# Kernel optimization log

Hardware: AMD Instinct MI355X
Metric: run time of the kernel (lower is better)

Reference implementation:

```python
import math
import jax, jax.numpy as jnp
from jax import lax

D_MODEL = 1024
BATCH = 8
SEQ = 2048
DEPTH = 1
DEC_BATCH = 128
DEC_SEQ = 8
PAST_LEN = 16384

D_FF = 2816
POOL_WINDOWS = (2, 4, 8, 16)
N_POOL_GROUPS = 4
POOL_WIDTH = D_MODEL
POOL_GROUP = POOL_WIDTH // N_POOL_GROUPS
POOL_HIST = 16 - 1
SSD_EXPAND = 2
D_INNER = SSD_EXPAND * D_MODEL
SSD_HEAD_DIM = 64
N_SSD_HEADS = D_INNER // SSD_HEAD_DIM
N_SSD_GROUPS = 4
HEADS_PER_GROUP = N_SSD_HEADS // N_SSD_GROUPS
D_STATE = 128
CONV_WIDTH = 4
BC_DIM = N_SSD_GROUPS * D_STATE
CONV_DIM = D_INNER + 2 * BC_DIM
CHUNK = 128
N_BRANCHES = 2
IN_PROJ_DIM = POOL_WIDTH + D_INNER + CONV_DIM + N_SSD_HEADS + N_BRANCHES * D_MODEL
EPS = 1e-6


def rmsnorm(x, g):
    xf = x.astype(jnp.float32)
    y = xf * lax.rsqrt(jnp.mean(xf * xf, axis=-1, keepdims=True) + EPS)
    return (y * g.astype(jnp.float32)).astype(x.dtype)


def swiglu(x, w_in, w_out):
    gu = x @ w_in
    g, u = gu[..., :D_FF], gu[..., D_FF:]
    return (jax.nn.silu(g) * u) @ w_out


def pool_mix(u_ext, T, out_pos0, w_group, scale):
    Bsz = u_ext.shape[0]
    f32 = jnp.float32
    uf = u_ext.astype(f32)
    cs = jnp.concatenate([jnp.zeros((Bsz, 1, POOL_WIDTH), f32), jnp.cumsum(uf, axis=1)], axis=1)
    pos = out_pos0 + jnp.arange(T)
    means = []
    for gi, w in enumerate(POOL_WINDOWS):
        c0, c1 = gi * POOL_GROUP, (gi + 1) * POOL_GROUP
        s = cs[:, POOL_HIST + 1:, c0:c1] - cs[:, POOL_HIST + 1 - w:POOL_HIST + 1 - w + T, c0:c1]
        cnt = jnp.minimum(pos + 1, w).astype(f32)
        means.append(s / cnt[None, :, None])
    d = jnp.concatenate(means, axis=-1) - uf[:, POOL_HIST:]
    d = d.astype(u_ext.dtype).reshape(Bsz, T, N_POOL_GROUPS, POOL_GROUP)
    y = jnp.einsum('btgc,gcd->btgd', d, w_group).reshape(Bsz, T, POOL_WIDTH)
    return y * scale


def causal_conv(xbc, hist, w, b):
    T = xbc.shape[1]
    xp = jnp.concatenate([hist, xbc], axis=1)
    y = b + xp[:, 0:T] * w[0]
    for k in range(1, CONV_WIDTH):
        y = y + xp[:, k:k + T] * w[k]
    return jax.nn.silu(y), xp[:, -(CONV_WIDTH - 1):]


def ssd_scan(x, dt, A, bm, cm, h0):
    f32 = jnp.float32
    Bsz, T = x.shape[0], x.shape[1]
    L = min(CHUNK, T)
    pad = (-T) % L
    if pad:
        padf = lambda a: jnp.pad(a, [(0, 0), (0, pad)] + [(0, 0)] * (a.ndim - 2))
        x, dt, bm, cm = padf(x), padf(dt), padf(bm), padf(cm)
    Tp = T + pad
    nc = Tp // L
    G, R, P, N = N_SSD_GROUPS, HEADS_PER_GROUP, SSD_HEAD_DIM, D_STATE
    xr = x.astype(f32).reshape(Bsz, nc, L, G, R, P)
    dtr = dt.astype(f32).reshape(Bsz, nc, L, G, R)
    br = bm.astype(f32).reshape(Bsz, nc, L, G, N)
    cr = cm.astype(f32).reshape(Bsz, nc, L, G, N)
    a_cs = jnp.cumsum(dtr * A.reshape(G, R), axis=2)
    xdt = xr * dtr[..., None]
    acs_t = jnp.moveaxis(a_cs, 2, -1)
    causal = jnp.tril(jnp.ones((L, L), dtype=bool))
    seg = jnp.where(causal, acs_t[..., :, None] - acs_t[..., None, :], -jnp.inf)
    decay = jnp.exp(seg)
    cb = jnp.einsum('bclgn,bcsgn->bcgls', cr, br)
    y_diag = jnp.einsum('bcgrls,bcsgrp->bclgrp', cb[:, :, :, None] * decay, xdt)
    decay_end = jnp.exp(a_cs[:, :, -1:] - a_cs)
    st = jnp.einsum('bclgn,bclgr,bclgrp->bcgrpn', br, decay_end, xdt)
    chunk_decay = jnp.exp(a_cs[:, :, -1])

    def step(h, inp):
        s_c, d_c = inp
        return h * d_c[..., None, None] + s_c, h

    h_last, h_prev = lax.scan(step, h0.astype(f32).reshape(Bsz, G, R, P, N),
                              (jnp.moveaxis(st, 1, 0), jnp.moveaxis(chunk_decay, 1, 0)))
    h_prev = jnp.moveaxis(h_prev, 0, 1)
    y_off = jnp.einsum('bclgn,bcgrpn,bclgr->bclgrp', cr, h_prev, jnp.exp(a_cs))
    y = (y_diag + y_off).reshape(Bsz, Tp, N_SSD_HEADS, P)[:, :T]
    return y, h_last.reshape(Bsz, N_SSD_HEADS, P, N)


def token_mixing(hn, pool_hist, out_pos0, conv_hist, ssm_h0, w_in, pool_w_group, pool_scale,
                 pool_w_out, conv_w, conv_b, dt_bias, a_log, d_skip, ssd_norm, ssd_w_out, w_o):
    f32 = jnp.float32
    Bsz, T, _ = hn.shape
    proj = hn @ w_in
    s1 = POOL_WIDTH
    s2 = s1 + D_INNER
    s3 = s2 + CONV_DIM
    s4 = s3 + N_SSD_HEADS
    u, z, xbc, dt_raw, gate_logits = (proj[..., :s1], proj[..., s1:s2], proj[..., s2:s3],
                                      proj[..., s3:s4], proj[..., s4:])
    u_ext = jnp.concatenate([pool_hist.astype(u.dtype), u], axis=1)
    branch_pool = pool_mix(u_ext, T, out_pos0, pool_w_group, pool_scale) @ pool_w_out
    new_pool = u_ext[:, -POOL_HIST:]
    xbc_c, new_conv = causal_conv(xbc, conv_hist.astype(xbc.dtype), conv_w, conv_b)
    xs = xbc_c[..., :D_INNER].reshape(Bsz, T, N_SSD_HEADS, SSD_HEAD_DIM)
    bm = xbc_c[..., D_INNER:D_INNER + BC_DIM].reshape(Bsz, T, N_SSD_GROUPS, D_STATE)
    cm = xbc_c[..., D_INNER + BC_DIM:].reshape(Bsz, T, N_SSD_GROUPS, D_STATE)
    dt = jax.nn.softplus(dt_raw.astype(f32) + dt_bias.astype(f32))
    A = -jnp.exp(a_log.astype(f32))
    y, new_ssm = ssd_scan(xs, dt, A, bm, cm, ssm_h0)
    y = y + d_skip.astype(f32)[:, None] * xs.astype(f32)
    yg = (y.reshape(Bsz, T, D_INNER) * jax.nn.silu(z.astype(f32)))
    yg = yg.reshape(Bsz, T, N_SSD_GROUPS, D_INNER // N_SSD_GROUPS)
    yg = yg * lax.rsqrt(jnp.mean(yg * yg, axis=-1, keepdims=True) + EPS)
    y = (yg.reshape(Bsz, T, D_INNER) * ssd_norm.astype(f32)).astype(hn.dtype)
    branch_ssd = y @ ssd_w_out
    gates = jax.nn.sigmoid(gate_logits.astype(f32)).reshape(Bsz, T, N_BRANCHES, D_MODEL)
    merged = (gates[:, :, 0] * branch_pool.astype(f32) + gates[:, :, 1] * branch_ssd.astype(f32)).astype(hn.dtype)
    return merged @ w_o, new_pool, new_conv, new_ssm


def setup_inputs(seed: int = 0) -> dict:
    key = jax.random.key(seed)
    ks = iter(jax.random.split(key, 32))
    nrm = lambda shape, scale: scale * jax.random.normal(next(ks), shape, jnp.float32)
    gain = lambda shape: 1.0 + nrm(shape, 0.05)
    Lr = DEPTH
    x_prompt = nrm((BATCH, SEQ, D_MODEL), 1.0)
    x_sample = nrm((DEC_BATCH, DEC_SEQ, D_MODEL), 1.0)
    state_pool = nrm((Lr, DEC_BATCH, POOL_HIST, POOL_WIDTH), 1.0)
    state_conv = nrm((Lr, DEC_BATCH, CONV_WIDTH - 1, CONV_DIM), 1.0)
    state_ssm = nrm((Lr, DEC_BATCH, N_SSD_HEADS, SSD_HEAD_DIM, D_STATE), 0.5)
    norm_ffn1 = gain((Lr, D_MODEL))
    ffn1_w_in = nrm((Lr, D_MODEL, 2 * D_FF), D_MODEL ** -0.5)
    ffn1_w_out = nrm((Lr, D_FF, D_MODEL), D_FF ** -0.5)
    norm_mix = gain((Lr, D_MODEL))
    w_in = nrm((Lr, D_MODEL, IN_PROJ_DIM), D_MODEL ** -0.5)
    pool_w_group = nrm((Lr, N_POOL_GROUPS, POOL_GROUP, POOL_GROUP), POOL_GROUP ** -0.5)
    pool_scale = gain((Lr, POOL_WIDTH))
    pool_w_out = nrm((Lr, POOL_WIDTH, D_MODEL), POOL_WIDTH ** -0.5)
    conv_w = nrm((Lr, CONV_WIDTH, CONV_DIM), CONV_WIDTH ** -0.5)
    conv_b = nrm((Lr, CONV_DIM), 0.02)
    dt0 = jnp.exp(jax.random.uniform(next(ks), (Lr, N_SSD_HEADS), jnp.float32,
                                     minval=math.log(1e-3), maxval=math.log(1e-1)))
    dt_bias = dt0 + jnp.log(-jnp.expm1(-dt0))
    a_log = jnp.log(jax.random.uniform(next(ks), (Lr, N_SSD_HEADS), jnp.float32, minval=1.0, maxval=16.0))
    d_skip = gain((Lr, N_SSD_HEADS))
    ssd_norm = gain((Lr, D_INNER))
    ssd_w_out = nrm((Lr, D_INNER, D_MODEL), D_INNER ** -0.5)
    w_o = nrm((Lr, D_MODEL, D_MODEL), D_MODEL ** -0.5)
    norm_ffn2 = gain((Lr, D_MODEL))
    ffn2_w_in = nrm((Lr, D_MODEL, 2 * D_FF), D_MODEL ** -0.5)
    ffn2_w_out = nrm((Lr, D_FF, D_MODEL), D_FF ** -0.5)
    norm_final = gain((D_MODEL,))
    return {'x_prompt': x_prompt, 'x_sample': x_sample, 'state_pool': state_pool,
            'state_conv': state_conv, 'state_ssm': state_ssm, 'norm_ffn1': norm_ffn1,
            'ffn1_w_in': ffn1_w_in, 'ffn1_w_out': ffn1_w_out, 'norm_mix': norm_mix, 'w_in': w_in,
            'pool_w_group': pool_w_group, 'pool_scale': pool_scale, 'pool_w_out': pool_w_out,
            'conv_w': conv_w, 'conv_b': conv_b, 'dt_bias': dt_bias, 'a_log': a_log,
            'd_skip': d_skip, 'ssd_norm': ssd_norm, 'ssd_w_out': ssd_w_out, 'w_o': w_o,
            'norm_ffn2': norm_ffn2, 'ffn2_w_in': ffn2_w_in, 'ffn2_w_out': ffn2_w_out,
            'norm_final': norm_final}


def reference(x_prompt, x_sample, state_pool, state_conv, state_ssm, norm_ffn1, ffn1_w_in,
              ffn1_w_out, norm_mix, w_in, pool_w_group, pool_scale, pool_w_out, conv_w, conv_b,
              dt_bias, a_log, d_skip, ssd_norm, ssd_w_out, w_o, norm_ffn2, ffn2_w_in,
              ffn2_w_out, norm_final):
    def layer(x, pool_hist, out_pos0, conv_hist, h0, l):
        x = x + 0.5 * swiglu(rmsnorm(x, norm_ffn1[l]), ffn1_w_in[l], ffn1_w_out[l])
        mix, new_pool, new_conv, new_ssm = token_mixing(
            rmsnorm(x, norm_mix[l]), pool_hist, out_pos0, conv_hist, h0, w_in[l], pool_w_group[l],
            pool_scale[l], pool_w_out[l], conv_w[l], conv_b[l], dt_bias[l], a_log[l], d_skip[l],
            ssd_norm[l], ssd_w_out[l], w_o[l])
        x = x + mix
        x = x + 0.5 * swiglu(rmsnorm(x, norm_ffn2[l]), ffn2_w_in[l], ffn2_w_out[l])
        return x, new_pool, new_conv, new_ssm

    xp, xs = x_prompt, x_sample
    pp, cp, sp, ps, cs, ss = [], [], [], [], [], []
    for l in range(DEPTH):
        xp, a, b, c = layer(xp, jnp.zeros((BATCH, POOL_HIST, POOL_WIDTH), xp.dtype), 0,
                            jnp.zeros((BATCH, CONV_WIDTH - 1, CONV_DIM), xp.dtype),
                            jnp.zeros((BATCH, N_SSD_HEADS, SSD_HEAD_DIM, D_STATE), jnp.float32), l)
        pp.append(a); cp.append(b); sp.append(c)
        xs, d, e, f = layer(xs, state_pool[l], PAST_LEN, state_conv[l], state_ssm[l], l)
        ps.append(d); cs.append(e); ss.append(f)
    y_prompt = rmsnorm(xp, norm_final)
    y_sample = rmsnorm(xs, norm_final)
    return (y_prompt, y_sample, jnp.stack(pp), jnp.stack(cp), jnp.stack(sp),
            jnp.stack(ps), jnp.stack(cs), jnp.stack(ss))
```

## Files before the change

### kernel.hip

```cpp
#include <hip/hip_runtime.h>
#include <cstdio>
#include <cstdint>
namespace pg8 {
#define PG8_LAS __attribute__((address_space(3)))
typedef unsigned short bf16_t;
typedef short bf16x8 __attribute__((ext_vector_type(8)));
typedef float f32x4 __attribute__((ext_vector_type(4)));
typedef unsigned u32x4 __attribute__((ext_vector_type(4)));
constexpr int BM = 256, BK = 64, HALF = 128, HTB = HALF * BK * 2  , STAGE_BYTES = 8 * HTB, NXCD = 8, WGM = 8;

__host__ __device__ __forceinline__ int lds_byte(int r, int c) { const int st = (r >> 4) * 2 + (c >> 5), rr = r & 15, cc = c & 31, ob = rr * 64 + cc * 2; return st * 1024 + (ob ^ (((ob >> 9) & 1) << 5)); }
__host__ __device__ __forceinline__ void stage_rc(int b, int& R, int& C) { const int st = b / 1024, sb = b % 1024, swz = sb ^ (((sb >> 9) & 1) << 5); R = (st >> 1) * 16 + swz / 64; C = (st & 1) * 32 + (swz % 64) / 2; }
__host__ __device__ __forceinline__ int perm32(int rho) { const int n = rho >> 4, i = rho & 15; return 8 * (i >> 2) + 4 * n + (i & 3); }

struct Unit { int pm, pn; };
struct Gemm { const bf16_t* A; const bf16_t* Bt; int M, N, K, lda, ldb, a_pn_off; };

struct StaticOrder {
    int nM, nN, nwg, G, c;
    __host__ __device__ void init(int M, int N, int G_, int c_) { nM = M / BM; nN = N / BM; nwg = nM * nN; G = G_; c = c_; }
    __host__ __device__ bool next(int i, Unit& u) const {
        const long L = (long)i * G + c; if (L >= nwg) return false;
        int wgid = (int)L; { const int q = nwg / NXCD, r = nwg % NXCD, xcd = wgid % NXCD, off = wgid / NXCD; wgid = (xcd < r ? xcd * (q + 1) : r * (q + 1) + (xcd - r) * q) + off; }
        const int nig = WGM * nN, gid = wgid / nig, fm = gid * WGM, gsz = (nM - fm) < WGM ? (nM - fm) : WGM;
// ... 237 lines not shown
                for (int m = 0; m < 4; ++m)
#pragma unroll
                    for (int n = 0; n < 2; ++n) acc[a][b][m][n] = (f32x4){0.f, 0.f, 0.f, 0.f};
        cur = nxt; cA = nA; cB = nB; ++ui;
        if constexpr (ALIGN_EPI) { if (wr == 1) PG8_BAR; }
    }
    PG8_WAIT_V(0);
    if constexpr (!ALIGN_EPI) { if (wr == 0) PG8_BAR; }
    PG8_BAR;
    if constexpr (Epi::AFTER_DRAIN) { E.fused(acc, cur, wr, wc, fr, fq, lds, wid, lane); S.done(cur); }
#undef PG8_SA
#undef PG8_SB
#undef PG8_STAGE
#undef PG8_LDA
#undef PG8_LDB
#undef PG8_MMA
#undef PG8_WAIT_V
#undef PG8_WAIT_L
#undef PG8_BAR
#undef PG8_SCHED
}
}

#include <hip/hip_cooperative_groups.h>
namespace cg = cooperative_groups;
#ifndef ONE_LAUNCH
#define ONE_LAUNCH 1
#endif
#define LAS __attribute__((address_space(3)))
typedef unsigned short bf16;
typedef unsigned u32x4 __attribute__((ext_vector_type(4)));
typedef unsigned u32x2 __attribute__((ext_vector_type(2)));
typedef float f32x4 __attribute__((ext_vector_type(4)));
typedef short bf16x8 __attribute__((ext_vector_type(8)));
constexpr int NWAVES = 8, NTHR = 512;
constexpr int MP = 16384, MS = 1024, M = MP + MS;
constexpr int D = 1024, FF = 2816, NPROJ = 8224, NPROJ_PAD = 8448;
constexpr float EPS = 1e-6f;
constexpr int N_PHASES = 12;
constexpr size_t O_Y = 0, O_PP = 17825792, O_CP = 17948672, O_SP = 18022400, O_PS = 20119552, O_CS = 22085632, O_SS = 23265280, O_END = 56819712;
constexpr size_t MiB = 1u << 20;
constexpr size_t WS_W1A = 0, WS_W1B = 11 * MiB, WS_WIN = WS_W1B + 5632 * 1024, WS_WPG = WS_WIN + (size_t)NPROJ_PAD * 1024 * 2, WS_WPO = WS_WPG + 512 * 1024, WS_WSO = WS_WPO + 2 * MiB,
                 WS_WO = WS_WSO + 4 * MiB, WS_W2A = WS_WO + 2 * MiB, WS_W2B = WS_W2A + 11 * MiB, WS_WEND = WS_W2B + 5632 * 1024;
constexpr size_t SZ1K = (size_t)M * 1024 * 2, SZ2K = 2 * SZ1K, SZ3K = 3 * SZ1K;
constexpr size_t WS_SMALL = 58 * MiB;
constexpr size_t WS_SSQ = WS_SMALL, WS_DT = WS_SSQ + (size_t)M * 16 * 4, WS_SMALL_END = WS_DT + (size_t)M * 32 * 4;
constexpr size_t WS_XB = 62 * MiB;
constexpr size_t WS_RA = WS_XB + SZ1K;
constexpr size_t WS_RB = WS_RA + SZ3K;
constexpr size_t WS_RC = WS_RB + SZ3K;
constexpr size_t WS_RD = WS_RC + SZ1K;
constexpr size_t WS_RE = WS_RD + SZ2K;
constexpr size_t WS_RF = WS_RE + SZ2K;
constexpr size_t WS_END = WS_RF + SZ1K;
static_assert(WS_WEND <= WS_SMALL && WS_SMALL_END <= WS_XB && WS_END <= 512 * MiB, "d_ws map");
constexpr int LDS_BYTES = 158720;

__device__ __forceinline__ unsigned f2bf(float f) { unsigned u = __float_as_uint(f); return (u + 0x7fffu + ((u >> 16) & 1u)) >> 16; }
__device__ __forceinline__ unsigned pk2(float lo, float hi) { return f2bf(lo) | (f2bf(hi) << 16); }
__device__ __forceinline__ float bflo(unsigned w) { return __uint_as_float(w << 16); }
__device__ __forceinline__ float bfhi(unsigned w) { return __uint_as_float(w & 0xffff0000u); }
__device__ __forceinline__ float bf2f(bf16 v) { return __uint_as_float((unsigned)v << 16); }
__device__ __forceinline__ float wave_sum(float v) {
#pragma unroll
    for (int o = 1; o < 64; o <<= 1) v += __shfl_xor(v, o);
    return v;
}
#define LDS_WAIT() asm volatile("s_waitcnt lgkmcnt(0)" ::: "memory")
struct F8 { float v[8]; };
__device__ __forceinline__ F8 unpack8(u32x4 w) { F8 r; r.v[0] = bflo(w.x); r.v[1] = bfhi(w.x); r.v[2] = bflo(w.y); r.v[3] = bfhi(w.y); r.v[4] = bflo(w.z); r.v[5] = bfhi(w.z); r.v[6] = bflo(w.w); r.v[7] = bfhi(w.w); return r; }
__device__ __forceinline__ u32x4 pack8(const F8& a) { u32x4 w; w.x = pk2(a.v[0], a.v[1]); w.y = pk2(a.v[2], a.v[3]); w.z = pk2(a.v[4], a.v[5]); w.w = pk2(a.v[6], a.v[7]); return w; }
__device__ __forceinline__ F8 loadf8(const float* p) { const f32x4 a = *(const f32x4*)p, b = *(const f32x4*)(p + 4); F8 r; r.v[0] = a[0]; r.v[1] = a[1]; r.v[2] = a[2]; r.v[3] = a[3]; r.v[4] = b[0]; r.v[5] = b[1]; r.v[6] = b[2]; r.v[7] = b[3]; return r; }
__device__ __forceinline__ void storef8(float* p, const F8& a) { *(f32x4*)p = (f32x4){a.v[0], a.v[1], a.v[2], a.v[3]}; *(f32x4*)(p + 4) = (f32x4){a.v[4], a.v[5], a.v[6], a.v[7]}; }
__device__ __forceinline__ F8 zero8() { F8 r;
#pragma unroll
    for (int i = 0; i < 8; ++i) r.v[i] = 0.f;
    return r; }

struct Args { const float* in[25]; float* out; unsigned char* ws; int ph_lo, ph_hi; };
enum { I_XP = 0, I_XS, I_SPOOL, I_SCONV, I_SSSM, I_NF1, I_F1IN, I_F1OUT, I_NMIX, I_WIN, I_PWG, I_PSC, I_PWO, I_CW, I_CB, I_DTB, I_ALOG, I_DSKIP, I_SNORM, I_SWO, I_WO, I_NF2, I_F2IN, I_F2OUT, I_NFIN };

__device__ __forceinline__ void p0_item(const float* W, int K, int N, bf16* WT, int row_off, int mode, const float* gain, LAS float* scr, int item, int lane) {
    const int nblk = N / 32, kb = item / nblk, nb = item % nblk, k0 = 64 * kb, n0 = 32 * nb;
#pragma unroll 8
    for (int i = 0; i < 32; ++i) { const int kk = 2 * i + (lane >> 5); const float gk = gain ? gain[k0 + kk] : 1.0f; scr[kk * 33 + (lane & 31)] = W[(size_t)(k0 + kk) * N + n0 + (lane & 31)] * gk; }
    LDS_WAIT(); asm volatile("" ::: "memory");
    int dr = n0;
    if (mode == 1) { if (n0 < FF) dr = (n0 >> 7) * 256 + (n0 & 127); else { const int j = n0 - FF; dr = (j >> 7) * 256 + 128 + (j & 127); } }
    else if (mode == 2) { if (n0 >= 6176) dr = n0 - 32; else if (n0 >= 6144) dr = 8192 + (n0 - 6144); }
    const int c = lane & 7;
#pragma unroll
    for (int j = 0; j < 4; ++j) { const int n = (lane >> 3) + 8 * j; const LAS float* s = scr + (8 * c) * 33 + n;
        u32x4 o; o.x = pk2(s[0 * 33], s[1 * 33]); o.y = pk2(s[2 * 33], s[3 * 33]); o.z = pk2(s[4 * 33], s[5 * 33]); o.w = pk2(s[6 * 33], s[7 * 33]);
        *(u32x4*)(WT + (size_t)(row_off + dr + n) * K + k0 + 8 * c) = o; }
    LDS_WAIT(); asm volatile("" ::: "memory");
}
__device__ __forceinline__ void phase0(const Args& a, LAS unsigned char* lds, int G, int tid) {
    const int lane = tid & 63, wave = __builtin_amdgcn_readfirstlane(tid >> 6);
    LAS float* scr = (LAS float*)(lds + wave * 16384);
    const int gw = blockIdx.x * NWAVES + wave, NGW = G * NWAVES;
    unsigned char* ws = a.ws;
    constexpr int I1A = 16 * 176, I1B = 44 * 32, IIN = 16 * 257, IPG = 4 * 32, IPO = 16 * 32, ISO = 32 * 32, IWO = 16 * 32;
    constexpr int NITEMS = 2 * I1A + 2 * I1B + IIN + IPG + IPO + ISO + IWO;
    for (int it = gw; it < NITEMS; it += NGW) {
        int r = it;
        if (r < I1A) { p0_item(a.in[I_F1IN], D, 2 * FF, (bf16*)(ws + WS_W1A), 0, 1, a.in[I_NF1], scr, r, lane); continue; } r -= I1A;
        if (r < I1A) { p0_item(a.in[I_F2IN], D, 2 * FF, (bf16*)(ws + WS_W2A), 0, 1, a.in[I_NF2], scr, r, lane); continue; } r -= I1A;
        if (r < IIN) { p0_item(a.in[I_WIN], D, NPROJ, (bf16*)(ws + WS_WIN), 0, 2, a.in[I_NMIX], scr, r, lane); continue; } r -= IIN;
        if (r < I1B) { p0_item(a.in[I_F1OUT], FF, D, (bf16*)(ws + WS_W1B), 0, 0, nullptr, scr, r, lane); continue; } r -= I1B;
        if (r < I1B) { p0_item(a.in[I_F2OUT], FF, D, (bf16*)(ws + WS_W2B), 0, 0, nullptr, scr, r, lane); continue; } r -= I1B;
        if (r < IPG) { const int g = r >> 5; p0_item(a.in[I_PWG] + (size_t)g * 65536, 256, 256, (bf16*)(ws + WS_WPG), g * 256, 0, nullptr, scr, r & 31, lane); continue; } r -= IPG;
        if (r < IPO) { p0_item(a.in[I_PWO], D, D, (bf16*)(ws + WS_WPO), 0, 0, a.in[I_PSC], scr, r, lane); continue; } r -= IPO;
        if (r < ISO) { p0_item(a.in[I_SWO], 2048, D, (bf16*)(ws + WS_WSO), 0, 0, a.in[I_SNORM], scr, r, lane); continue; } r -= ISO;
        p0_item(a.in[I_WO], D, D, (bf16*)(ws + WS_WO), 0, 0, nullptr, scr, r, lane);
    }
    { u32x4* z = (u32x4*)(ws + WS_WIN + (size_t)NPROJ * 1024 * 2); const int n16 = (NPROJ_PAD - NPROJ) * 1024 * 2 / 16;
      for (int i = blockIdx.x * NTHR + tid; i < n16; i += G * NTHR) z[i] = (u32x4){0u, 0u, 0u, 0u}; }
    bf16* XN = (bf16*)(ws + WS_XB);
    for (int m = gw; m < M; m += NGW) {
        const float* xrow = (m < MP) ? a.in[I_XP] + (size_t)m * D : a.in[I_XS] + (size_t)(m - MP) * D;
        const f32x4* xr = (const f32x4*)xrow + lane;
        f32x4 v[4]; float s = 0.f;
#pragma unroll
        for (int j = 0; j < 4; ++j) { v[j] = xr[64 * j]; s += (v[j][0] * v[j][0] + v[j][1] * v[j][1]) + (v[j][2] * v[j][2] + v[j][3] * v[j][3]); }
        const float rstd = __builtin_amdgcn_rsqf(wave_sum(s) * (1.f / D) + EPS);
        u32x2* o8 = (u32x2*)(XN + (size_t)m * D) + lane;
#pragma unroll
        for (int j = 0; j < 4; ++j) { u32x2 w; w.x = pk2(v[j][0] * rstd, v[j][1] * rstd); w.y = pk2(v[j][2] * rstd, v[j][3] * rstd); o8[64 * j] = w; }
    }
}

__device__ __forceinline__ void phase4(const Args& a, int G, int tid) {
    unsigned char* ws = a.ws;
    const bf16* U = (const bf16*)(ws + WS_RC); const bf16* XBC = (const bf16*)(ws + WS_RA);
    bf16* Dp = (bf16*)(ws + WS_RF); bf16* XC = (bf16*)(ws + WS_RB);
    const float* spool = a.in[I_SPOOL]; const float* sconv = a.in[I_SCONV];
    const int gt = blockIdx.x * NTHR + tid, NT = G * NTHR;
    for (int u = gt; u < 65536 + 16384; u += NT) {
        const bool smp = u >= 65536; int b, t0, nrows, slab;
        if (!smp) { slab = u & 127; t0 = ((u >> 7) & 63) * 32; b = u >> 13; nrows = 32; }
        else { const int v = u - 65536; slab = v & 127; b = v >> 7; t0 = 0; nrows = 8; }
        const int c0 = slab * 8, w = 2 << (c0 >> 8);
        const size_t rowbase = smp ? (size_t)MP + b * 8 : (size_t)b * 2048;
        F8 s = zero8();
        for (int j = 1; j < w; ++j) {
            const int i = t0 - j;
            if (i >= 0) { const F8 x = unpack8(*(const u32x4*)(U + (rowbase + i) * 1024 + c0));
#pragma unroll
                for (int e = 0; e < 8; ++e) s.v[e] += x.v[e]; }
            else if (smp) { const F8 x = loadf8(spool + ((size_t)b * 15 + 15 + i) * 1024 + c0);
#pragma unroll
                for (int e = 0; e < 8; ++e) s.v[e] += x.v[e]; }
        }
        for (int t = t0; t < t0 + nrows; ++t) {
            const F8 cur = unpack8(*(const u32x4*)(U + (rowbase + t) * 1024 + c0));
            const float cnt = smp ? (float)w : (float)((t + 1 < w) ? t + 1 : w);
            F8 d;
#pragma unroll
            for (int e = 0; e < 8; ++e) { s.v[e] += cur.v[e]; d.v[e] = s.v[e] / cnt - cur.v[e]; }
            *(u32x4*)(Dp + (rowbase + t) * 1024 + c0) = pack8(d);
            const int i = t - w + 1;
            if (i >= 0) { const F8 x = unpack8(*(const u32x4*)(U + (rowbase + i) * 1024 + c0));
#pragma unroll
                for (int e = 0; e < 8; ++e) s.v[e] -= x.v[e]; }
            else if (smp) { const F8 x = loadf8(spool + ((size_t)b * 15 + 15 + i) * 1024 + c0);
#pragma unroll
                for (int e = 0; e < 8; ++e) s.v[e] -= x.v[e]; }
        }
    }
    const float* cw = a.in[I_CW]; const float* cb = a.in[I_CB];
    for (int u = gt; u < 196608 + 49152; u += NT) {
        const bool smp = u >= 196608; int b, t0, nrows, slab;
        if (!smp) { slab = u % 384; const int q = u / 384; t0 = (q & 63) * 32; b = q >> 6; nrows = 32; }
        else { const int v = u - 196608; slab = v % 384; b = v / 384; t0 = 0; nrows = 8; }
        const int c0 = slab * 8;
        const size_t rowbase = smp ? (size_t)MP + b * 8 : (size_t)b * 2048;
        const F8 w0 = loadf8(cw + c0), w1 = loadf8(cw + 3072 + c0), w2 = loadf8(cw + 6144 + c0), w3 = loadf8(cw + 9216 + c0), bi = loadf8(cb + c0);
        F8 xm3, xm2, xm1;
        if (smp) { xm3 = loadf8(sconv + ((size_t)b * 3 + 0) * 3072 + c0); xm2 = loadf8(sconv + ((size_t)b * 3 + 1) * 3072 + c0); xm1 = loadf8(sconv + ((size_t)b * 3 + 2) * 3072 + c0); }
        else if (t0 == 0) { xm3 = zero8(); xm2 = zero8(); xm1 = zero8(); }
        else { xm3 = unpack8(*(const u32x4*)(XBC + (rowbase + t0 - 3) * 3072 + c0)); xm2 = unpack8(*(const u32x4*)(XBC + (rowbase + t0 - 2) * 3072 + c0)); xm1 = unpack8(*(const u32x4*)(XBC + (rowbase + t0 - 1) * 3072 + c0)); }
        for (int t = t0; t < t0 + nrows; ++t) {
            const F8 cur = unpack8(*(const u32x4*)(XBC + (rowbase + t) * 3072 + c0));
            F8 y;
#pragma unroll
            for (int e = 0; e < 8; ++e) { const float v = bi.v[e] + xm3.v[e] * w0.v[e] + xm2.v[e] * w1.v[e] + xm1.v[e] * w2.v[e] + cur.v[e] * w3.v[e]; y.v[e] = v / (1.0f + __expf(-v)); }
            *(u32x4*)(XC + (rowbase + t) * 3072 + c0) = pack8(y);
            xm3 = xm2; xm2 = xm1; xm1 = cur;
        }
    }
    for (int u = gt; u < (8 + 128) * 15 * 128; u += NT) {
        const int slab = u & 127, rj = u >> 7, c0 = slab * 8;
        if (rj < 120) { const int b = rj / 15, j = rj % 15;
            storef8(a.out + O_PP + ((size_t)b * 15 + j) * 1024 + c0, unpack8(*(const u32x4*)(U + ((size_t)b * 2048 + 2033 + j) * 1024 + c0))); }
        else { const int r2 = rj - 120, b = r2 / 15, j = r2 % 15;
            const F8 v = (j < 7) ? loadf8(spool + ((size_t)b * 15 + 8 + j) * 1024 + c0) : unpack8(*(const u32x4*)(U + ((size_t)MP + b * 8 + (j - 7)) * 1024 + c0));
            storef8(a.out + O_PS + ((size_t)b * 15 + j) * 1024 + c0, v); }
    }
    for (int u = gt; u < (8 + 128) * 3 * 384; u += NT) {
        const int slab = u % 384, rj = u / 384, c0 = slab * 8;
        if (rj < 24) { const int b = rj / 3, j = rj % 3;
            storef8(a.out + O_CP + ((size_t)b * 3 + j) * 3072 + c0, unpack8(*(const u32x4*)(XBC + ((size_t)b * 2048 + 2045 + j) * 3072 + c0))); }
        else { const int r2 = rj - 24, b = r2 / 3, j = r2 % 3;
            storef8(a.out + O_CS + ((size_t)b * 3 + j) * 3072 + c0, unpack8(*(const u32x4*)(XBC + ((size_t)MP + b * 8 + 5 + j) * 3072 + c0))); }
    }
}

#define MFMA16(p, q, c) __builtin_amdgcn_mfma_f32_16x16x32_bf16((p), (q), (c), 0, 0, 0)
constexpr int LDW = 136;
__device__ __forceinline__ void ssd_prompt_unit(LAS unsigned char* lds, int b, int h, const bf16* XC, const float* DT, const bf16* Z, bf16* YG, const float* a_log, const float* d_skip, float* out_ssm, int tid) {
    const int wave = __builtin_amdgcn_readfirstlane(tid >> 6), lane = tid & 63, l16 = lane & 15, quad = lane >> 4, g = h >> 3;
    LAS bf16* Cs = (LAS bf16*)lds;
    LAS bf16* Bs = Cs + 128 * LDW;
    LAS bf16* BT = Bs + 128 * LDW;
    LAS bf16* XT = BT + 128 * LDW;
    LAS bf16* XwT = XT + 64 * LDW;
    LAS bf16* Hb = XwT + 64 * LDW;
    LAS float* acs = (LAS float*)(Hb + 64 * LDW);
    LAS float* dts = acs + 128;
    const float A = -__expf(a_log[h]), Dh = d_skip[h];
    f32x4 hacc[4];
#pragma unroll
    for (int pt = 0; pt < 4; ++pt) hacc[pt] = (f32x4){0.f, 0.f, 0.f, 0.f};
    for (int i = tid; i < 64 * LDW / 2; i += NTHR) ((LAS unsigned*)Hb)[i] = 0u;
    for (int c = 0; c < 16; ++c) {
        const size_t row0 = (size_t)b * 2048 + c * 128;
        u32x4 cgv[4], bgv[4], xgv[2];
#pragma unroll
        for (int i = 0; i < 4; ++i) { const int idx = tid + NTHR * i, l = idx >> 4, seg = idx & 15; const bf16* rp = XC + (row0 + l) * 3072 + g * 128 + seg * 8;
            cgv[i] = *(const u32x4*)(rp + 2560); bgv[i] = *(const u32x4*)(rp + 2048); }
#pragma unroll
        for (int i = 0; i < 2; ++i) { const int idx = tid + NTHR * i, l = idx >> 3, seg = idx & 7; xgv[i] = *(const u32x4*)(XC + (row0 + l) * 3072 + h * 64 + seg * 8); }
        if (wave == 0) {
            const float d0 = DT[(row0 + lane) * 32 + h], d1 = DT[(row0 + 64 + lane) * 32 + h];
            float a0 = d0 * A, a1 = d1 * A;
#pragma unroll
            for (int o = 1; o < 64; o <<= 1) { const float t0 = __shfl_up(a0, o), t1 = __shfl_up(a1, o); if (lane >= o) { a0 += t0; a1 += t1; } }
            a1 += __shfl(a0, 63);
            acs[lane] = a0; acs[64 + lane] = a1; dts[lane] = d0; dts[64 + lane] = d1;
        }
        __syncthreads();
        const float a_end = acs[127];
#pragma unroll
        for (int i = 0; i < 4; ++i) { const int idx = tid + NTHR * i, l = idx >> 4, seg = idx & 15;
            *(LAS u32x4*)(Cs + l * LDW + seg * 8) = cgv[i]; *(LAS u32x4*)(Bs + l * LDW + seg * 8) = bgv[i];
            const u32x4 w = bgv[i]; LAS bf16* bt = BT + (seg * 8) * LDW + l;
            bt[0 * LDW] = (bf16)(w.x & 0xffffu); bt[1 * LDW] = (bf16)(w.x >> 16); bt[2 * LDW] = (bf16)(w.y & 0xffffu); bt[3 * LDW] = (bf16)(w.y >> 16);
            bt[4 * LDW] = (bf16)(w.z & 0xffffu); bt[5 * LDW] = (bf16)(w.z >> 16); bt[6 * LDW] = (bf16)(w.w & 0xffffu); bt[7 * LDW] = (bf16)(w.w >> 16); }
#pragma unroll
        for (int i = 0; i < 2; ++i) { const int idx = tid + NTHR * i, l = idx >> 3, seg = idx & 7;
            const float dtl = dts[l], wl = dtl * __expf(a_end - acs[l]); const F8 x = unpack8(xgv[i]);
            LAS bf16* xt = XT + (seg * 8) * LDW + l; LAS bf16* xw = XwT + (seg * 8) * LDW + l;
#pragma unroll
            for (int e = 0; e < 8; ++e) { xt[e * LDW] = (bf16)f2bf(x.v[e] * dtl); xw[e * LDW] = (bf16)f2bf(x.v[e] * wl); } }
        __syncthreads();
        const int lrow = 16 * wave + l16;
        bf16x8 cf[4];
#pragma unroll
        for (int kk = 0; kk < 4; ++kk) cf[kk] = *(const LAS bf16x8*)(Cs + lrow * LDW + kk * 32 + quad * 8);
        const float acs_l = acs[lrow];
        f32x4 yo[4];
#pragma unroll
        for (int pt = 0; pt < 4; ++pt) { f32x4 t = (f32x4){0.f, 0.f, 0.f, 0.f};
#pragma unroll
            for (int kk = 0; kk < 4; ++kk) t = MFMA16(*(const LAS bf16x8*)(Hb + (16 * pt + l16) * LDW + kk * 32 + quad * 8), cf[kk], t);
            yo[pt] = t; }
        const int nct = (wave | 1) + 1;
        for (int ct = 0; ct < nct; ++ct) {
            f32x4 t = (f32x4){0.f, 0.f, 0.f, 0.f};
            if (ct <= wave) {
#pragma unroll
                for (int kk = 0; kk < 4; ++kk) t = MFMA16(*(const LAS bf16x8*)(Bs + (16 * ct + l16) * LDW + kk * 32 + quad * 8), cf[kk], t);
                const f32x4 as = *(const LAS f32x4*)(acs + 16 * ct + 4 * quad);
#pragma unroll
                for (int r = 0; r < 4; ++r) { const int s = 16 * ct + 4 * quad + r; t[r] = (s <= lrow) ? t[r] * __expf(acs_l - as[r]) : 0.f; }
            }
            u32x2 w; w.x = pk2(t[0], t[1]); w.y = pk2(t[2], t[3]);
            *(LAS u32x2*)(Cs + lrow * LDW + 16 * ct + 4 * quad) = w;
        }
        f32x4 yd[4];
#pragma unroll
        for (int pt = 0; pt < 4; ++pt) yd[pt] = (f32x4){0.f, 0.f, 0.f, 0.f};
        const int nks = (wave >> 1) + 1;
        for (int ks = 0; ks < nks; ++ks) { const bf16x8 gq = *(const LAS bf16x8*)(Cs + lrow * LDW + ks * 32 + quad * 8);
#pragma unroll
            for (int pt = 0; pt < 4; ++pt) yd[pt] = MFMA16(*(const LAS bf16x8*)(XT + (16 * pt + l16) * LDW + ks * 32 + quad * 8), gq, yd[pt]); }
        { const float el = __expf(acs_l); const size_t row = row0 + lrow;
#pragma unroll
          for (int pt = 0; pt < 4; ++pt) { const int p0 = 16 * pt + 4 * quad;
              const u32x2 xr = *(const u32x2*)(XC + row * 3072 + h * 64 + p0), zr = *(const u32x2*)(Z + row * 2048 + h * 64 + p0);
              const float xv[4] = {bflo(xr.x), bfhi(xr.x), bflo(xr.y), bfhi(xr.y)}, zv[4] = {bflo(zr.x), bfhi(zr.x), bflo(zr.y), bfhi(zr.y)};
              float o[4];
#pragma unroll
              for (int r = 0; r < 4; ++r) { const float y = yd[pt][r] + el * yo[pt][r] + Dh * xv[r]; o[r] = y * (zv[r] / (1.0f + __expf(-zv[r]))); }
              u32x2 w; w.x = pk2(o[0], o[1]); w.y = pk2(o[2], o[3]);
              *(u32x2*)(YG + row * 2048 + h * 64 + p0) = w; } }
        __syncthreads();
        { const float cd = __expf(a_end);
#pragma unroll
          for (int pt = 0; pt < 4; ++pt) { f32x4 t = hacc[pt] * cd;
#pragma unroll
              for (int kk = 0; kk < 4; ++kk) t = MFMA16(*(const LAS bf16x8*)(BT + (16 * wave + l16) * LDW + kk * 32 + quad * 8), *(const LAS bf16x8*)(XwT + (16 * pt + l16) * LDW + kk * 32 + quad * 8), t);
              hacc[pt] = t;
              u32x2 w; w.x = pk2(t[0], t[1]); w.y = pk2(t[2], t[3]);
              *(LAS u32x2*)(Hb + (16 * pt + l16) * LDW + 16 * wave + 4 * quad) = w; } }
    }
#pragma unroll
    for (int pt = 0; pt < 4; ++pt) *(f32x4*)(out_ssm + ((size_t)(b * 32 + h) * 64 + 16 * pt + l16) * 128 + 16 * wave + 4 * quad) = hacc[pt];
    __syncthreads();
}
__device__ __forceinline__ void ssd_sample_unit(int b, int h, const bf16* XC, const float* DT, const bf16* Z, bf16* YG, const float* a_log, const float* d_skip, const float* st_in, float* st_out, int tid) {
    const int p = tid >> 3, nq = tid & 7, g = h >> 3;
    const size_t so = ((size_t)(b * 32 + h) * 64 + p) * 128 + nq * 16;
    f32x4 hv[4];
#pragma unroll
    for (int j = 0; j < 4; ++j) hv[j] = *(const f32x4*)(st_in + so + 4 * j);
    const float A = -__expf(a_log[h]), Dh = d_skip[h];
#pragma unroll 2
    for (int t = 0; t < 8; ++t) {
        const size_t row = (size_t)MP + b * 8 + t;
        const float dt = DT[row * 32 + h], dA = __expf(dt * A);
        const float xv = bf2f(XC[row * 3072 + h * 64 + p]);
        const bf16* bp = XC + row * 3072 + 2048 + g * 128 + nq * 16;
        const F8 B0 = unpack8(*(const u32x4*)bp), B1 = unpack8(*(const u32x4*)(bp + 8)), C0 = unpack8(*(const u32x4*)(bp + 512)), C1 = unpack8(*(const u32x4*)(bp + 520));
        const float coef = dt * xv; float y = 0.f;
#pragma unroll
        for (int j = 0; j < 4; ++j) {
#pragma unroll
            for (int e = 0; e < 4; ++e) { const int k = 4 * j + e; const float Bv = k < 8 ? B0.v[k & 7] : B1.v[k & 7], Cv = k < 8 ? C0.v[k & 7] : C1.v[k & 7];
                const float hn = hv[j][e] * dA + coef * Bv; hv[j][e] = hn; y += hn * Cv; } }
        y += __shfl_xor(y, 1); y += __shfl_xor(y, 2); y += __shfl_xor(y, 4);
        y += Dh * xv;
        const float z = bf2f(Z[row * 2048 + h * 64 + p]);
        const float yg = y * (z / (1.0f + __expf(-z)));
        if (nq == 0) YG[row * 2048 + h * 64 + p] = (bf16)f2bf(yg);
    }
#pragma unroll
    for (int j = 0; j < 4; ++j) *(f32x4*)(st_out + so + 4 * j) = hv[j];
}

__global__ void __launch_bounds__(NTHR, 2) fwd_kernel(Args a) {
    extern __shared__ __attribute__((aligned(16))) unsigned char lds_raw[];
    LAS unsigned char* lds = (LAS unsigned char*)lds_raw;
    const int tid = threadIdx.x, G = gridDim.x, lane = tid & 63, wave = __builtin_amdgcn_readfirstlane(tid >> 6);
    unsigned char* ws = a.ws;
    const int lo = a.ph_lo, hi = a.ph_hi;
    using namespace pg8;
    bf16* XB = (bf16*)(ws + WS_XB); bf16* HID = (bf16*)(ws + WS_RA); float* SSQ = (float*)(ws + WS_SSQ); float* DT = (float*)(ws + WS_DT);
    float* X = a.out + O_Y;
#define IN(k) (lo <= (k) && (k) < hi)
#define SEAM(k) do { if ((k) + 1 < hi) cg::this_grid().sync(); } while (0)
    if (IN(0)) { phase0(a, lds, G, tid); SEAM(0); }
    if (IN(1)) {
        Gemm g{XB, (const bf16_t*)(ws + WS_W1A), M, 2 * FF, D, D, D, 0}; StaticOrder S; S.init(M, 2 * FF, G, (int)blockIdx.x);
        EpiSwiGLU E{HID, nullptr};
        gemm_phase<EpiSwiGLU, StaticOrder, true, true>(lds, g, S, E); SEAM(1);
    }
    if (IN(2)) {
        Gemm g{HID, (const bf16_t*)(ws + WS_W1B), M, D, FF, FF, FF, 0}; StaticOrder S; S.init(M, D, G, (int)blockIdx.x);
        EpiResid E{a.in[I_XP], a.in[I_XS] - (size_t)MP * D, X, XB, SSQ, 0.5f};
        gemm_phase<EpiResid, StaticOrder, true, true>(lds, g, S, E); SEAM(2);
    }
    if (IN(3)) {
        Gemm g{XB, (const bf16_t*)(ws + WS_WIN), M, NPROJ_PAD, D, D, D, 0}; StaticOrder S; S.init(M, NPROJ_PAD, G, (int)blockIdx.x);
        EpiInProj E{(bf16*)(ws + WS_RC), (bf16*)(ws + WS_RD), (bf16*)(ws + WS_RA), (bf16*)(ws + WS_RE), DT, a.in[I_DTB], SSQ};
        gemm_phase<EpiInProj, StaticOrder, true, true>(lds, g, S, E); SEAM(3);
    }
    if (IN(4)) { phase4(a, G, tid); SEAM(4); }
    if (IN(5)) {
        const bf16* XC = (const bf16*)(ws + WS_RB); const bf16* Z = (const bf16*)(ws + WS_RD); bf16* YG = (bf16*)(ws + WS_RA);
        for (int u = blockIdx.x; u < 256; u += G) ssd_prompt_unit(lds, u >> 5, u & 31, XC, DT, Z, YG, a.in[I_ALOG], a.in[I_DSKIP], a.out + O_SP, tid);
        for (int u = blockIdx.x; u < 4096; u += G) ssd_sample_unit(u >> 5, u & 31, XC, DT, Z, YG, a.in[I_ALOG], a.in[I_DSKIP], a.in[I_SSSM], a.out + O_SS, tid);
        __syncthreads();
        Gemm g{(const bf16_t*)(ws + WS_RF), (const bf16_t*)(ws + WS_WPG), M, D, 256, D, 256, 256}; StaticOrder S; S.init(M, D, G, (int)blockIdx.x);
        EpiPlain E{(bf16*)(ws + WS_RC)};
        gemm_phase<EpiPlain, StaticOrder, true, true>(lds, g, S, E); SEAM(5);
    }
    if (IN(6)) {
        Gemm g{(const bf16_t*)(ws + WS_RC), (const bf16_t*)(ws + WS_WPO), M, D, D, D, D, 0}; StaticOrder S; S.init(M, D, G, (int)blockIdx.x);
        EpiPlain E{(bf16*)(ws + WS_RB)};
        gemm_phase<EpiPlain, StaticOrder, true, true>(lds, g, S, E);
        bf16* YG = (bf16*)(ws + WS_RA);
        for (int u = blockIdx.x * NWAVES + wave; u < M * 4; u += G * NWAVES) {
            u32x4* p = (u32x4*)(YG + (size_t)u * 512) + lane; F8 v = unpack8(*p); float s = 0.f;
#pragma unroll
            for (int e = 0; e < 8; ++e) s += v.v[e] * v.v[e];
            const float r = __builtin_amdgcn_rsqf(wave_sum(s) * (1.0f / 512.0f) + EPS);
#pragma unroll
            for (int e = 0; e < 8; ++e) v.v[e] *= r;
            *p = pack8(v);
        }
        SEAM(6);
    }
    if (IN(7)) {
        Gemm g{(const bf16_t*)(ws + WS_RA), (const bf16_t*)(ws + WS_WSO), M, D, 2048, 2048, 2048, 0}; StaticOrder S; S.init(M, D, G, (int)blockIdx.x);
        EpiMerge E{(const bf16_t*)(ws + WS_RE), (const bf16_t*)(ws + WS_RB), (bf16*)(ws + WS_RB + SZ1K)};
        gemm_phase<EpiMerge, StaticOrder, true, true>(lds, g, S, E); SEAM(7);
    }
    if (IN(8)) {
        Gemm g{(const bf16_t*)(ws + WS_RB + SZ1K), (const bf16_t*)(ws + WS_WO), M, D, D, D, D, 0}; StaticOrder S; S.init(M, D, G, (int)blockIdx.x);
        EpiResid E{X, X, X, XB, SSQ, 1.0f};
        gemm_phase<EpiResid, StaticOrder, true, true>(lds, g, S, E); SEAM(8);
    }
    if (IN(9)) {
        Gemm g{XB, (const bf16_t*)(ws + WS_W2A), M, 2 * FF, D, D, D, 0}; StaticOrder S; S.init(M, 2 * FF, G, (int)blockIdx.x);
        EpiSwiGLU E{HID, SSQ};
        gemm_phase<EpiSwiGLU, StaticOrder, true, true>(lds, g, S, E); SEAM(9);
    }
    if (IN(10)) {
        Gemm g{HID, (const bf16_t*)(ws + WS_W2B), M, D, FF, FF, FF, 0}; StaticOrder S; S.init(M, D, G, (int)blockIdx.x);
        EpiResid E{X, X, X, XB, SSQ, 0.5f};
        gemm_phase<EpiResid, StaticOrder, true, true>(lds, g, S, E); SEAM(10);
    }
    if (IN(11)) {
        const float* gn = a.in[I_NFIN];
        for (int m = blockIdx.x * NWAVES + wave; m < M; m += G * NWAVES) {
            f32x4* xr = (f32x4*)(X + (size_t)m * D) + lane; f32x4 v[4]; float s = 0.f;
#pragma unroll
            for (int j = 0; j < 4; ++j) { v[j] = xr[64 * j]; s += (v[j][0] * v[j][0] + v[j][1] * v[j][1]) + (v[j][2] * v[j][2] + v[j][3] * v[j][3]); }
            const float rstd = __builtin_amdgcn_rsqf(wave_sum(s) * (1.f / D) + EPS);
#pragma unroll
            for (int j = 0; j < 4; ++j) { const f32x4 gv = ((const f32x4*)gn)[lane + 64 * j]; xr[64 * j] = v[j] * rstd * gv; }
        }
    }
#undef IN
#undef SEAM
}

extern "C" void kernel_launch(void* const* d_in, const int* in_sizes, int n_in, void* d_out, int out_size, void* d_ws, size_t ws_size, hipStream_t stream) {
    static int grid = 0;
    if (grid == 0) {
        if (n_in != 25 || out_size != (int)O_END || ws_size < WS_END) { fprintf(stderr, "kernel_launch: unexpected sizes n_in %d out %d ws %zu (need %zu)\n", n_in, out_size, ws_size, (size_t)WS_END); grid = -1; return; }
        int dev = 0, cus = 0, per_cu = 0;
        hipGetDevice(&dev); hipDeviceGetAttribute(&cus, hipDeviceAttributeMultiprocessorCount, dev);
        if (hipFuncSetAttribute((const void*)fwd_kernel, hipFuncAttributeMaxDynamicSharedMemorySize, LDS_BYTES) != hipSuccess) { fprintf(stderr, "kernel_launch: hipFuncSetAttribute failed\n"); grid = -1; return; }
        hipOccupancyMaxActiveBlocksPerMultiprocessor(&per_cu, (const void*)fwd_kernel, NTHR, LDS_BYTES);
        (void)hipGetLastError();
        if (per_cu < 1) fprintf(stderr, "kernel_launch: occupancy query says %d blocks per CU\n", per_cu);
        grid = cus;
    }
    if (grid < 0) return;
    Args a{};
    for (int i = 0; i < 25; ++i) a.in[i] = (const float*)d_in[i];
    a.out = (float*)d_out; a.ws = (unsigned char*)d_ws;
#if ONE_LAUNCH
    a.ph_lo = 0; a.ph_hi = N_PHASES;
    void* args[] = {&a};
    hipError_t e = hipLaunchCooperativeKernel((const void*)fwd_kernel, dim3(grid), dim3(NTHR), args, LDS_BYTES, stream);
    if (e != hipSuccess) fprintf(stderr, "cooperative launch failed: %s (grid %d)\n", hipGetErrorString(e), grid);
#else
    for (int ph = 0; ph < N_PHASES; ++ph) { a.ph_lo = ph; a.ph_hi = ph + 1; hipLaunchKernelGGL(fwd_kernel, dim3(grid), dim3(NTHR), LDS_BYTES, stream, a); }
#endif
}
```

Baseline: 2.219 ms.

## Batch global loads ahead of compute in elementwise and scan phases

Several memory-bound phases (weight transpose, input and final RMSNorm, pooling window sums, causal conv, SSD decode step, gated-norm pass) now issue all of their global loads for several rows up front, before any dependent arithmetic. The norm passes have each wave handle two or four rows per iteration, and the per-row gain load in the transpose is replaced by one load plus a lane shuffle. The aim is more loads in flight and fewer serialized latency stalls. The cost is higher register pressure, which could lower occupancy or cause spills. The row-pairing also assumes row counts that divide evenly.

```diff
diff --git a/kernel.hip b/kernel.hip
--- a/kernel.hip
+++ b/kernel.hip
@@ -343,8 +343,12 @@
 
 __device__ __forceinline__ void p0_item(const float* W, int K, int N, bf16* WT, int row_off, int mode, const float* gain, LAS float* scr, int item, int lane) {
     const int nblk = N / 32, kb = item / nblk, nb = item % nblk, k0 = 64 * kb, n0 = 32 * nb;
-#pragma unroll 8
-    for (int i = 0; i < 32; ++i) { const int kk = 2 * i + (lane >> 5); const float gk = gain ? gain[k0 + kk] : 1.0f; scr[kk * 33 + (lane & 31)] = W[(size_t)(k0 + kk) * N + n0 + (lane & 31)] * gk; }
+    const float gv = gain ? gain[k0 + lane] : 1.0f;
+    float wv[32];
+#pragma unroll
+    for (int i = 0; i < 32; ++i) { const int kk = 2 * i + (lane >> 5); wv[i] = W[(size_t)(k0 + kk) * N + n0 + (lane & 31)]; }
+#pragma unroll
+    for (int i = 0; i < 32; ++i) { const int kk = 2 * i + (lane >> 5); scr[kk * 33 + (lane & 31)] = wv[i] * __shfl(gv, kk); }
     LDS_WAIT(); asm volatile("" ::: "memory");
     int dr = n0;
     if (mode == 1) { if (n0 < FF) dr = (n0 >> 7) * 256 + (n0 & 127); else { const int j = n0 - FF; dr = (j >> 7) * 256 + 128 + (j & 127); } }
@@ -378,16 +382,23 @@
     { u32x4* z = (u32x4*)(ws + WS_WIN + (size_t)NPROJ * 1024 * 2); const int n16 = (NPROJ_PAD - NPROJ) * 1024 * 2 / 16;
       for (int i = blockIdx.x * NTHR + tid; i < n16; i += G * NTHR) z[i] = (u32x4){0u, 0u, 0u, 0u}; }
     bf16* XN = (bf16*)(ws + WS_XB);
-    for (int m = gw; m < M; m += NGW) {
-        const float* xrow = (m < MP) ? a.in[I_XP] + (size_t)m * D : a.in[I_XS] + (size_t)(m - MP) * D;
+    for (int m0 = gw * 2; m0 < M; m0 += NGW * 2) {
+        const float* xrow = (m0 < MP) ? a.in[I_XP] + (size_t)m0 * D : a.in[I_XS] + (size_t)(m0 - MP) * D;
         const f32x4* xr = (const f32x4*)xrow + lane;
-        f32x4 v[4]; float s = 0.f;
-#pragma unroll
-        for (int j = 0; j < 4; ++j) { v[j] = xr[64 * j]; s += (v[j][0] * v[j][0] + v[j][1] * v[j][1]) + (v[j][2] * v[j][2] + v[j][3] * v[j][3]); }
-        const float rstd = __builtin_amdgcn_rsqf(wave_sum(s) * (1.f / D) + EPS);
-        u32x2* o8 = (u32x2*)(XN + (size_t)m * D) + lane;
-#pragma unroll
-        for (int j = 0; j < 4; ++j) { u32x2 w; w.x = pk2(v[j][0] * rstd, v[j][1] * rstd); w.y = pk2(v[j][2] * rstd, v[j][3] * rstd); o8[64 * j] = w; }
+        f32x4 v[2][4]; float s[2] = {0.f, 0.f};
+#pragma unroll
+        for (int q = 0; q < 2; ++q)
+#pragma unroll
+            for (int j = 0; j < 4; ++j) v[q][j] = xr[256 * q + 64 * j];
+#pragma unroll
+        for (int q = 0; q < 2; ++q)
+#pragma unroll
+            for (int j = 0; j < 4; ++j) s[q] += (v[q][j][0] * v[q][j][0] + v[q][j][1] * v[q][j][1]) + (v[q][j][2] * v[q][j][2] + v[q][j][3] * v[q][j][3]);
+#pragma unroll
+        for (int q = 0; q < 2; ++q) { const float rstd = __builtin_amdgcn_rsqf(wave_sum(s[q]) * (1.f / D) + EPS);
+            u32x2* o8 = (u32x2*)(XN + (size_t)(m0 + q) * D) + lane;
+#pragma unroll
+            for (int j = 0; j < 4; ++j) { u32x2 w; w.x = pk2(v[q][j][0] * rstd, v[q][j][1] * rstd); w.y = pk2(v[q][j][2] * rstd, v[q][j][3] * rstd); o8[64 * j] = w; } }
     }
 }
 
@@ -403,30 +414,35 @@
         else { const int v = u - 65536; slab = v & 127; b = v >> 7; t0 = 0; nrows = 8; }
         const int c0 = slab * 8, w = 2 << (c0 >> 8);
         const size_t rowbase = smp ? (size_t)MP + b * 8 : (size_t)b * 2048;
+        const bf16* Ub = U + rowbase * 1024 + c0; const float* hb = spool + ((size_t)b * 15 + 15) * 1024 + c0;
         F8 s = zero8();
         for (int j = 1; j < w; ++j) {
             const int i = t0 - j;
-            if (i >= 0) { const F8 x = unpack8(*(const u32x4*)(U + (rowbase + i) * 1024 + c0));
+            if (i >= 0) { const F8 x = unpack8(*(const u32x4*)(Ub + (ptrdiff_t)i * 1024));
 #pragma unroll
                 for (int e = 0; e < 8; ++e) s.v[e] += x.v[e]; }
-            else if (smp) { const F8 x = loadf8(spool + ((size_t)b * 15 + 15 + i) * 1024 + c0);
+            else if (smp) { const F8 x = loadf8(hb + (ptrdiff_t)i * 1024);
 #pragma unroll
                 for (int e = 0; e < 8; ++e) s.v[e] += x.v[e]; }
         }
-        for (int t = t0; t < t0 + nrows; ++t) {
-            const F8 cur = unpack8(*(const u32x4*)(U + (rowbase + t) * 1024 + c0));
-            const float cnt = smp ? (float)w : (float)((t + 1 < w) ? t + 1 : w);
-            F8 d;
-#pragma unroll
-            for (int e = 0; e < 8; ++e) { s.v[e] += cur.v[e]; d.v[e] = s.v[e] / cnt - cur.v[e]; }
-            *(u32x4*)(Dp + (rowbase + t) * 1024 + c0) = pack8(d);
-            const int i = t - w + 1;
-            if (i >= 0) { const F8 x = unpack8(*(const u32x4*)(U + (rowbase + i) * 1024 + c0));
-#pragma unroll
-                for (int e = 0; e < 8; ++e) s.v[e] -= x.v[e]; }
-            else if (smp) { const F8 x = loadf8(spool + ((size_t)b * 15 + 15 + i) * 1024 + c0);
-#pragma unroll
-                for (int e = 0; e < 8; ++e) s.v[e] -= x.v[e]; }
+        for (int tb = t0; tb < t0 + nrows; tb += 8) {
+            u32x4 curw[8]; F8 oldv[8];
+#pragma unroll
+            for (int k = 0; k < 8; ++k) curw[k] = *(const u32x4*)(Ub + (size_t)(tb + k) * 1024);
+#pragma unroll
+            for (int k = 0; k < 8; ++k) { const int i = tb + k - w + 1;
+                if (i >= 0) oldv[k] = unpack8(*(const u32x4*)(Ub + (ptrdiff_t)i * 1024));
+                else if (smp) oldv[k] = loadf8(hb + (ptrdiff_t)i * 1024);
+                else oldv[k] = zero8(); }
+#pragma unroll
+            for (int k = 0; k < 8; ++k) {
+                const int t = tb + k; const F8 cur = unpack8(curw[k]);
+                const float cnt = smp ? (float)w : (float)((t + 1 < w) ? t + 1 : w);
+                F8 d;
+#pragma unroll
+                for (int e = 0; e < 8; ++e) { s.v[e] += cur.v[e]; d.v[e] = s.v[e] / cnt - cur.v[e]; s.v[e] -= oldv[k].v[e]; }
+                *(u32x4*)(Dp + (rowbase + t) * 1024 + c0) = pack8(d);
+            }
         }
     }
     const float* cw = a.in[I_CW]; const float* cb = a.in[I_CB];
@@ -441,13 +457,19 @@
         if (smp) { xm3 = loadf8(sconv + ((size_t)b * 3 + 0) * 3072 + c0); xm2 = loadf8(sconv + ((size_t)b * 3 + 1) * 3072 + c0); xm1 = loadf8(sconv + ((size_t)b * 3 + 2) * 3072 + c0); }
         else if (t0 == 0) { xm3 = zero8(); xm2 = zero8(); xm1 = zero8(); }
         else { xm3 = unpack8(*(const u32x4*)(XBC + (rowbase + t0 - 3) * 3072 + c0)); xm2 = unpack8(*(const u32x4*)(XBC + (rowbase + t0 - 2) * 3072 + c0)); xm1 = unpack8(*(const u32x4*)(XBC + (rowbase + t0 - 1) * 3072 + c0)); }
-        for (int t = t0; t < t0 + nrows; ++t) {
-            const F8 cur = unpack8(*(const u32x4*)(XBC + (rowbase + t) * 3072 + c0));
-            F8 y;
-#pragma unroll
-            for (int e = 0; e < 8; ++e) { const float v = bi.v[e] + xm3.v[e] * w0.v[e] + xm2.v[e] * w1.v[e] + xm1.v[e] * w2.v[e] + cur.v[e] * w3.v[e]; y.v[e] = v / (1.0f + __expf(-v)); }
-            *(u32x4*)(XC + (rowbase + t) * 3072 + c0) = pack8(y);
-            xm3 = xm2; xm2 = xm1; xm1 = cur;
+        for (int tb = t0; tb < t0 + nrows; tb += 8) {
+            u32x4 curw[8];
+#pragma unroll
+            for (int k = 0; k < 8; ++k) curw[k] = *(const u32x4*)(XBC + (rowbase + tb + k) * 3072 + c0);
+#pragma unroll
+            for (int k = 0; k < 8; ++k) {
+                const F8 cur = unpack8(curw[k]);
+                F8 y;
+#pragma unroll
+                for (int e = 0; e < 8; ++e) { const float v = bi.v[e] + xm3.v[e] * w0.v[e] + xm2.v[e] * w1.v[e] + xm1.v[e] * w2.v[e] + cur.v[e] * w3.v[e]; y.v[e] = v / (1.0f + __expf(-v)); }
+                *(u32x4*)(XC + (rowbase + tb + k) * 3072 + c0) = pack8(y);
+                xm3 = xm2; xm2 = xm1; xm1 = cur;
+            }
         }
     }
     for (int u = gt; u < (8 + 128) * 15 * 128; u += NT) {
@@ -570,20 +592,27 @@
     for (int pt = 0; pt < 4; ++pt) *(f32x4*)(out_ssm + ((size_t)(b * 32 + h) * 64 + 16 * pt + l16) * 128 + 16 * wave + 4 * quad) = hacc[pt];
     __syncthreads();
 }
-__device__ __forceinline__ void ssd_sample_unit(int b, int h, const bf16* XC, const float* DT, const bf16* Z, bf16* YG, const float* a_log, const float* d_skip, const float* st_in, float* st_out, int tid) {
+__device__ __forceinline__ void ssd_sample_unit(int b, int h, const bf16* __restrict__ XC, const float* __restrict__ DT, const bf16* __restrict__ Z, bf16* __restrict__ YG, const float* a_log, const float* d_skip, const float* __restrict__ st_in, float* __restrict__ st_out, int tid) {
     const int p = tid >> 3, nq = tid & 7, g = h >> 3;
     const size_t so = ((size_t)(b * 32 + h) * 64 + p) * 128 + nq * 16;
     f32x4 hv[4];
 #pragma unroll
     for (int j = 0; j < 4; ++j) hv[j] = *(const f32x4*)(st_in + so + 4 * j);
     const float A = -__expf(a_log[h]), Dh = d_skip[h];
-#pragma unroll 2
+    const size_t rowb = (size_t)MP + b * 8;
+    float dtv[8]; bf16 xr[8], zr[8]; u32x4 Bq[8][2], Cq[8][2];
+#pragma unroll
     for (int t = 0; t < 8; ++t) {
-        const size_t row = (size_t)MP + b * 8 + t;
-        const float dt = DT[row * 32 + h], dA = __expf(dt * A);
-        const float xv = bf2f(XC[row * 3072 + h * 64 + p]);
+        const size_t row = rowb + t;
+        dtv[t] = DT[row * 32 + h]; xr[t] = XC[row * 3072 + h * 64 + p]; zr[t] = Z[row * 2048 + h * 64 + p];
         const bf16* bp = XC + row * 3072 + 2048 + g * 128 + nq * 16;
-        const F8 B0 = unpack8(*(const u32x4*)bp), B1 = unpack8(*(const u32x4*)(bp + 8)), C0 = unpack8(*(const u32x4*)(bp + 512)), C1 = unpack8(*(const u32x4*)(bp + 520));
+        Bq[t][0] = *(const u32x4*)bp; Bq[t][1] = *(const u32x4*)(bp + 8); Cq[t][0] = *(const u32x4*)(bp + 512); Cq[t][1] = *(const u32x4*)(bp + 520);
+    }
+    float ygv[8];
+#pragma unroll
+    for (int t = 0; t < 8; ++t) {
+        const float dt = dtv[t], dA = __expf(dt * A), xv = bf2f(xr[t]);
+        const F8 B0 = unpack8(Bq[t][0]), B1 = unpack8(Bq[t][1]), C0 = unpack8(Cq[t][0]), C1 = unpack8(Cq[t][1]);
         const float coef = dt * xv; float y = 0.f;
 #pragma unroll
         for (int j = 0; j < 4; ++j) {
@@ -592,9 +621,12 @@
                 const float hn = hv[j][e] * dA + coef * Bv; hv[j][e] = hn; y += hn * Cv; } }
         y += __shfl_xor(y, 1); y += __shfl_xor(y, 2); y += __shfl_xor(y, 4);
         y += Dh * xv;
-        const float z = bf2f(Z[row * 2048 + h * 64 + p]);
-        const float yg = y * (z / (1.0f + __expf(-z)));
-        if (nq == 0) YG[row * 2048 + h * 64 + p] = (bf16)f2bf(yg);
+        const float z = bf2f(zr[t]);
+        ygv[t] = y * (z / (1.0f + __expf(-z)));
+    }
+    if (nq == 0) {
+#pragma unroll
+        for (int t = 0; t < 8; ++t) YG[(rowb + t) * 2048 + h * 64 + p] = (bf16)f2bf(ygv[t]);
     }
 #pragma unroll
     for (int j = 0; j < 4; ++j) *(f32x4*)(st_out + so + 4 * j) = hv[j];
@@ -642,14 +674,18 @@
         EpiPlain E{(bf16*)(ws + WS_RB)};
         gemm_phase<EpiPlain, StaticOrder, true, true>(lds, g, S, E);
         bf16* YG = (bf16*)(ws + WS_RA);
-        for (int u = blockIdx.x * NWAVES + wave; u < M * 4; u += G * NWAVES) {
-            u32x4* p = (u32x4*)(YG + (size_t)u * 512) + lane; F8 v = unpack8(*p); float s = 0.f;
-#pragma unroll
-            for (int e = 0; e < 8; ++e) s += v.v[e] * v.v[e];
-            const float r = __builtin_amdgcn_rsqf(wave_sum(s) * (1.0f / 512.0f) + EPS);
-#pragma unroll
-            for (int e = 0; e < 8; ++e) v.v[e] *= r;
-            *p = pack8(v);
+        for (int u0 = (blockIdx.x * NWAVES + wave) * 4; u0 < M * 4; u0 += G * NWAVES * 4) {
+            u32x4* p = (u32x4*)(YG + (size_t)u0 * 512) + lane; u32x4 raw[4];
+#pragma unroll
+            for (int q = 0; q < 4; ++q) raw[q] = p[64 * q];
+#pragma unroll
+            for (int q = 0; q < 4; ++q) { F8 v = unpack8(raw[q]); float s = 0.f;
+#pragma unroll
+                for (int e = 0; e < 8; ++e) s += v.v[e] * v.v[e];
+                const float r = __builtin_amdgcn_rsqf(wave_sum(s) * (1.0f / 512.0f) + EPS);
+#pragma unroll
+                for (int e = 0; e < 8; ++e) v.v[e] *= r;
+                p[64 * q] = pack8(v); }
         }
         SEAM(6);
     }
@@ -675,13 +711,20 @@
     }
     if (IN(11)) {
         const float* gn = a.in[I_NFIN];
-        for (int m = blockIdx.x * NWAVES + wave; m < M; m += G * NWAVES) {
-            f32x4* xr = (f32x4*)(X + (size_t)m * D) + lane; f32x4 v[4]; float s = 0.f;
-#pragma unroll
-            for (int j = 0; j < 4; ++j) { v[j] = xr[64 * j]; s += (v[j][0] * v[j][0] + v[j][1] * v[j][1]) + (v[j][2] * v[j][2] + v[j][3] * v[j][3]); }
-            const float rstd = __builtin_amdgcn_rsqf(wave_sum(s) * (1.f / D) + EPS);
-#pragma unroll
-            for (int j = 0; j < 4; ++j) { const f32x4 gv = ((const f32x4*)gn)[lane + 64 * j]; xr[64 * j] = v[j] * rstd * gv; }
+        for (int m0 = (blockIdx.x * NWAVES + wave) * 2; m0 < M; m0 += G * NWAVES * 2) {
+            f32x4* xr = (f32x4*)(X + (size_t)m0 * D) + lane; f32x4 v[2][4]; float s[2] = {0.f, 0.f};
+#pragma unroll
+            for (int q = 0; q < 2; ++q)
+#pragma unroll
+                for (int j = 0; j < 4; ++j) v[q][j] = xr[256 * q + 64 * j];
+#pragma unroll
+            for (int q = 0; q < 2; ++q)
+#pragma unroll
+                for (int j = 0; j < 4; ++j) s[q] += (v[q][j][0] * v[q][j][0] + v[q][j][1] * v[q][j][1]) + (v[q][j][2] * v[q][j][2] + v[q][j][3] * v[q][j][3]);
+#pragma unroll
+            for (int q = 0; q < 2; ++q) { const float rstd = __builtin_amdgcn_rsqf(wave_sum(s[q]) * (1.f / D) + EPS);
+#pragma unroll
+                for (int j = 0; j < 4; ++j) { const f32x4 gv = ((const f32x4*)gn)[lane + 64 * j]; xr[256 * q + 64 * j] = v[q][j] * rstd * gv; } }
         }
     }
 #undef IN
```

Result: faster. 2.052 ms (-7.5%).
